# Kernel tuning notes

Hardware: AMD Instinct MI355X
Metric: run time of the kernel (lower is better)

The kernel has to match this reference:

```python
"""Hybrid diffusion / flow-matching backbone: DEPTH=2 post-norm (DeepNorm) adaLN layers over latent tokens.

Inputs:
  x     (BATCH, SEQ, D_MODEL)      noisy latent tokens (flattened grid, GRID_W columns)
  c     (BATCH, D_MODEL)           per-sample conditioning vector
  ctx   (BATCH, CTX_LEN, D_MODEL)  context tokens, an un-noised prefix sharing the layer weights
  c_ctx (D_MODEL,)                 learned constant conditioning vector for context tokens
Output:
  (BATCH, SEQ, D_MODEL) latent stream after the two layers.

Every layer: macaron half-step SwiGLU -> token mixing -> macaron half-step SwiGLU, each as
x <- LayerNorm(alpha*x + w*gate*f(adaLN(x))).
Even layer mixing: multi-scale pooling head groups (A) + windowed GQA with sinks and context keys (B),
from one combined input projection and one output projection.
Odd layer mixing: grouped 2-D Fourier mixing (C) followed by a linear map.
"""
import jax, jax.numpy as jnp
from jax import lax

D_MODEL = 1024
BATCH = 8
SEQ = 8192
DEPTH = 2

GRID_W = 64
CTX_LEN = 256
N_EVEN = (DEPTH + 1) // 2
N_ODD = DEPTH // 2
POOL_GROUPS = 4
POOL_WINDOWS = (2, 4, 8, 16)
POOL_DIM = D_MODEL // 2
POOL_GDIM = POOL_DIM // POOL_GROUPS
HEAD_DIM = 64
N_Q_HEADS = (D_MODEL // 2) // HEAD_DIM
N_KV_HEADS = 2
GQA_GROUP = N_Q_HEADS // N_KV_HEADS
Q_DIM = N_Q_HEADS * HEAD_DIM
KV_DIM = N_KV_HEADS * HEAD_DIM
WINDOW = 128
BLOCK = 128
ROPE_BASE = 10000.0
ROPE_HALF = HEAD_DIM // 2
IN_DIM = POOL_DIM + Q_DIM + 2 * KV_DIM
MIX_DIM = POOL_DIM + Q_DIM
FOURIER_GROUPS = 4
FOURIER_GDIM = D_MODEL // FOURIER_GROUPS
D_FF = 2816
N_MOD = 9
ALPHA = (2 * DEPTH) ** 0.25
BETA = (8 * DEPTH) ** -0.25
LN_EPS = 1e-5


def layer_norm(x, g=None, b=None):
    x32 = x.astype(jnp.float32)
    mu = jnp.mean(x32, axis=-1, keepdims=True)
    var = jnp.mean(jnp.square(x32 - mu), axis=-1, keepdims=True)
    y = (x32 - mu) * lax.rsqrt(var + LN_EPS)
    if g is not None:
        y = y * g.astype(jnp.float32) + b.astype(jnp.float32)
    return y.astype(x.dtype)


def modulate(x, shift, scale):
    return layer_norm(x) * (1 + scale) + shift


def swiglu(h, w1, w3, w2):
    return (jax.nn.silu(h @ w1) * (h @ w3)) @ w2


def rotate(t, ang):
    cos = jnp.cos(ang)[:, None, :].astype(t.dtype)
    sin = jnp.sin(ang)[:, None, :].astype(t.dtype)
    t1, t2 = jnp.split(t, 2, axis=-1)
    return jnp.concatenate([t1 * cos - t2 * sin, t1 * sin + t2 * cos], axis=-1)


def rope_2d(t, ang_row, ang_col):
    return jnp.concatenate([rotate(t[..., :ROPE_HALF], ang_row), rotate(t[..., ROPE_HALF:], ang_col)], axis=-1)


def pool_mixer(p, w_pool, pool_scale):
    b_, L, _ = p.shape
    p32 = p.astype(jnp.float32).reshape(b_, L, POOL_GROUPS, POOL_GDIM)
    csum = jnp.concatenate([jnp.zeros_like(p32[:, :1]), jnp.cumsum(p32, axis=1)], axis=1)
    t = jnp.arange(L)
    outs = []
    for g, w in enumerate(POOL_WINDOWS):
        lo = jnp.clip(t - w // 2, 0, L)
        hi = jnp.clip(t + w // 2, 0, L)
        cs = csum[:, :, g]
        win_sum = jnp.take(cs, hi, axis=1) - jnp.take(cs, lo, axis=1)
        mean = win_sum / (hi - lo).astype(jnp.float32)[None, :, None]
        outs.append((mean - p32[:, :, g]).astype(p.dtype) @ w_pool[g])
    return jnp.concatenate(outs, axis=-1) * pool_scale


def banded_gqa(q, k, v, k_ctx, v_ctx, sinks):
    b_, L = q.shape[:2]
    nb = L // BLOCK
    scale = HEAD_DIM ** -0.5
    qb = q.reshape(b_, nb, BLOCK, N_KV_HEADS, GQA_GROUP, HEAD_DIM)

    def band(t):
        tp = jnp.pad(t, ((0, 0), (BLOCK, BLOCK), (0, 0), (0, 0))).reshape(b_, nb + 2, BLOCK, N_KV_HEADS, HEAD_DIM)
        return jnp.concatenate([tp[:, :-2], tp[:, 1:-1], tp[:, 2:]], axis=2)

    kb, vb = band(k), band(v)
    s_loc = jnp.einsum('bnqhgd,bnkhd->bnhgqk', qb, kb).astype(jnp.float32) * scale
    s_ctx = jnp.einsum('bnqhgd,bchd->bnhgqc', qb, k_ctx).astype(jnp.float32) * scale
    qi = jnp.arange(BLOCK)[:, None]
    ki = jnp.arange(3 * BLOCK)[None, :]
    key_pos = jnp.arange(nb)[:, None, None] * BLOCK - BLOCK + ki[None]
    valid = (jnp.abs(ki - BLOCK - qi) <= WINDOW)[None] & (key_pos >= 0) & (key_pos < L)
    s_loc = jnp.where(valid[None, :, None, None], s_loc, -jnp.inf)
    sink = sinks.astype(jnp.float32).reshape(1, 1, N_KV_HEADS, GQA_GROUP, 1, 1)
    m = jnp.maximum(jnp.maximum(jnp.max(s_loc, axis=-1, keepdims=True), jnp.max(s_ctx, axis=-1, keepdims=True)), sink)
    e_loc = jnp.exp(s_loc - m)
    e_ctx = jnp.exp(s_ctx - m)
    denom = jnp.sum(e_loc, axis=-1, keepdims=True) + jnp.sum(e_ctx, axis=-1, keepdims=True) + jnp.exp(sink - m)
    out = (jnp.einsum('bnhgqk,bnkhd->bnhgqd', e_loc, vb.astype(jnp.float32))
           + jnp.einsum('bnhgqc,bchd->bnhgqd', e_ctx, v_ctx.astype(jnp.float32))) / denom
    out = jnp.transpose(out, (0, 1, 4, 2, 3, 5)).astype(q.dtype)
    return out.reshape(b_, L, Q_DIM)


def mixer_pool_attn(h, h_ctx, w_in, w_pool, pool_scale, sinks, w_out, ang_row, ang_col):
    b_, L, _ = h.shape
    u = h @ w_in
    p, q, k, v = jnp.split(u, [POOL_DIM, POOL_DIM + Q_DIM, POOL_DIM + Q_DIM + KV_DIM], axis=-1)
    kv_ctx = h_ctx @ w_in[:, POOL_DIM + Q_DIM:]
    k_ctx, v_ctx = jnp.split(kv_ctx, 2, axis=-1)
    n_ctx = h_ctx.shape[1]
    q = rope_2d(q.reshape(b_, L, N_Q_HEADS, HEAD_DIM), ang_row, ang_col)
    k = rope_2d(k.reshape(b_, L, N_KV_HEADS, HEAD_DIM), ang_row, ang_col)
    v = v.reshape(b_, L, N_KV_HEADS, HEAD_DIM)
    k_ctx = k_ctx.reshape(b_, n_ctx, N_KV_HEADS, HEAD_DIM)
    v_ctx = v_ctx.reshape(b_, n_ctx, N_KV_HEADS, HEAD_DIM)
    a = pool_mixer(p, w_pool, pool_scale)
    o = banded_gqa(q, k, v, k_ctx, v_ctx, sinks)
    return jnp.concatenate([a, o], axis=-1) @ w_out


def fourier_mixer(h, w_out):
    b_, L, _ = h.shape
    hg = h.astype(jnp.float32).reshape(b_, L, FOURIER_GROUPS, FOURIER_GDIM)
    f = jnp.fft.fft2(hg, axes=(1, 3), norm='ortho').real
    return f.reshape(b_, L, D_MODEL).astype(h.dtype) @ w_out


def setup_inputs(seed: int = 0) -> dict:
    key = jax.random.key(seed)
    ks = jax.random.split(key, 20)

    def nrm(k, shape, s):
        return jax.random.normal(k, shape, jnp.float32) * s

    return {
        'x': nrm(ks[0], (BATCH, SEQ, D_MODEL), 1.0),
        'c': nrm(ks[1], (BATCH, D_MODEL), 1.0),
        'ctx': nrm(ks[2], (BATCH, CTX_LEN, D_MODEL), 1.0),
        'c_ctx': nrm(ks[3], (D_MODEL,), 1.0),
        'ada_w': nrm(ks[4], (DEPTH, D_MODEL, N_MOD * D_MODEL), 0.5 * D_MODEL ** -0.5),
        'ada_b': nrm(ks[5], (DEPTH, N_MOD * D_MODEL), 0.02),
        'ln_g': 1.0 + nrm(ks[6], (DEPTH, 3, D_MODEL), 0.02),
        'ln_b': nrm(ks[7], (DEPTH, 3, D_MODEL), 0.02),
        'ffn1_w1': nrm(ks[8], (DEPTH, D_MODEL, D_FF), D_MODEL ** -0.5),
        'ffn1_w3': nrm(ks[9], (DEPTH, D_MODEL, D_FF), D_MODEL ** -0.5),
        'ffn1_w2': nrm(ks[10], (DEPTH, D_FF, D_MODEL), BETA * D_FF ** -0.5),
        'ffn2_w1': nrm(ks[11], (DEPTH, D_MODEL, D_FF), D_MODEL ** -0.5),
        'ffn2_w3': nrm(ks[12], (DEPTH, D_MODEL, D_FF), D_MODEL ** -0.5),
        'ffn2_w2': nrm(ks[13], (DEPTH, D_FF, D_MODEL), BETA * D_FF ** -0.5),
        'mix_w_in': nrm(ks[14], (N_EVEN, D_MODEL, IN_DIM), D_MODEL ** -0.5),
        'pool_w': nrm(ks[15], (N_EVEN, POOL_GROUPS, POOL_GDIM, POOL_GDIM), POOL_GDIM ** -0.5),
        'pool_scale': 1.0 + nrm(ks[16], (N_EVEN, POOL_DIM), 0.02),
        'attn_sinks': nrm(ks[17], (N_EVEN, N_Q_HEADS), 0.5),
        'mix_w_out': nrm(ks[18], (N_EVEN, MIX_DIM, D_MODEL), BETA * MIX_DIM ** -0.5),
        'fourier_w_out': nrm(ks[19], (N_ODD, D_MODEL, D_MODEL), BETA * D_MODEL ** -0.5),
    }


def reference(x, c, ctx, c_ctx, ada_w, ada_b, ln_g, ln_b, ffn1_w1, ffn1_w3, ffn1_w2, ffn2_w1, ffn2_w3, ffn2_w2,
              mix_w_in, pool_w, pool_scale, attn_sinks, mix_w_out, fourier_w_out):
    L = x.shape[1]
    ROWS = L // GRID_W
    row = jnp.repeat(jnp.arange(ROWS), GRID_W).astype(jnp.float32)
    col = jnp.tile(jnp.arange(GRID_W), ROWS).astype(jnp.float32)
    freqs = ROPE_BASE ** (-jnp.arange(0, ROPE_HALF, 2, dtype=jnp.float32) / ROPE_HALF)
    ang_row = row[:, None] * freqs[None]
    ang_col = col[:, None] * freqs[None]
    silu_c = jax.nn.silu(c)
    silu_cc = jax.nn.silu(c_ctx)
    for l in range(DEPTH):
        mod = (silu_c @ ada_w[l] + ada_b[l])[:, None, :]
        sh1, sc1, g1, sh2, sc2, g2, sh3, sc3, g3 = jnp.split(mod, N_MOD, axis=-1)
        y = swiglu(modulate(x, sh1, sc1), ffn1_w1[l], ffn1_w3[l], ffn1_w2[l])
        x = layer_norm(ALPHA * x + 0.5 * g1 * y, ln_g[l, 0], ln_b[l, 0])
        if l % 2 == 0:
            e = l // 2
            mod_c = (silu_cc @ ada_w[l][:, :5 * D_MODEL] + ada_b[l][:5 * D_MODEL])[None, None, :]
            csh1, csc1, cg1, csh2, csc2 = jnp.split(mod_c, 5, axis=-1)
            yc = swiglu(modulate(ctx, csh1, csc1), ffn1_w1[l], ffn1_w3[l], ffn1_w2[l])
            ctx = layer_norm(ALPHA * ctx + 0.5 * cg1 * yc, ln_g[l, 0], ln_b[l, 0])
            mix = mixer_pool_attn(modulate(x, sh2, sc2), modulate(ctx, csh2, csc2), mix_w_in[e], pool_w[e],
                                  pool_scale[e], attn_sinks[e], mix_w_out[e], ang_row, ang_col)
        else:
            mix = fourier_mixer(modulate(x, sh2, sc2), fourier_w_out[l // 2])
        x = layer_norm(ALPHA * x + g2 * mix, ln_g[l, 1], ln_b[l, 1])
        y = swiglu(modulate(x, sh3, sc3), ffn2_w1[l], ffn2_w3[l], ffn2_w2[l])
        x = layer_norm(ALPHA * x + 0.5 * g3 * y, ln_g[l, 2], ln_b[l, 2])
    return x
```

## Files before the change

### kernel.hip

```cpp
#include <hip/hip_runtime.h>
#include <hip/hip_cooperative_groups.h>
#include <cstdio>
#include <cstdint>
namespace cg = cooperative_groups;

#ifndef CHK
#define CHK 0
#endif

#define LAS __attribute__((address_space(3)))
typedef unsigned short bf16_t;
typedef short bf16x8 __attribute__((ext_vector_type(8)));
typedef short s16x4 __attribute__((ext_vector_type(4)));
typedef float f32x4 __attribute__((ext_vector_type(4)));
typedef float f32x2 __attribute__((ext_vector_type(2)));
typedef unsigned u32x4 __attribute__((ext_vector_type(4)));
typedef unsigned u32x2 __attribute__((ext_vector_type(2)));

constexpr int D = 1024, NBATCH = 8, SEQ = 8192, MLAT = NBATCH * SEQ, NCTX = 256, MCTX = NBATCH * NCTX, MR = MLAT + MCTX;
constexpr int DFF = 2816, NUP = 2 * DFF, INDIM = 1280;
constexpr float ALPHA = 1.41421356237f, LN_EPS = 1e-5f, LOG2E = 1.44269504089f;
constexpr size_t MiB = 1u << 20;
constexpr size_t WS_CTL = 0, WS_MOD = 1 * MiB, WS_ROPE = 2 * MiB, WS_WCH = 2 * MiB + 65536, WS_WA = WS_WCH + 262144, WS_WC = WS_WA + 131072, WS_WPBD = 3 * MiB;
constexpr size_t WS_WUP = 4 * MiB, WUP_SZ = (size_t)NUP * D * 2, WS_WDN = 48 * MiB, WDN_SZ = (size_t)D * DFF * 2, WS_WIN = 70 * MiB, WS_WOUT = 73 * MiB, WS_WF = 75 * MiB;
// ... 196 lines not shown

struct EpiPool {
    static constexpr bool PERM = true;
    bf16_t* O; const float* scale;
    __device__ __forceinline__ void operator()(const Acc& acc, const Unit& u, int wr, int wc, int fr, int fq) const {
        const int row0 = u.pm * 256 + wr * 64 + fr, col0 = u.pn * 256 + wc * 32 + 8 * fq;
#pragma unroll
        for (int bj = 0; bj < 2; ++bj) {
            const f32x4 s0 = *(const f32x4*)(scale + col0 + bj * 128), s1 = *(const f32x4*)(scale + col0 + bj * 128 + 4);
#pragma unroll
            for (int ai = 0; ai < 2; ++ai)
#pragma unroll
                for (int m = 0; m < 4; ++m) { const f32x4 v0 = acc[ai][bj][m][0] * s0, v1 = acc[ai][bj][m][1] * s1;
                    u32x4 w; w.x = cvt_pk_bf16(v0[0], v0[1]); w.y = cvt_pk_bf16(v0[2], v0[3]); w.z = cvt_pk_bf16(v1[0], v1[1]); w.w = cvt_pk_bf16(v1[2], v1[3]);
                    *(u32x4*)(O + (size_t)(row0 + ai * 128 + m * 16) * D + col0 + bj * 128) = w; }
        }
    }
};

struct F1Order { int G, c;
    __device__ bool next(int i, Unit& u) const { const int id = i * G + c; if (id >= 2048) return false; u.pm = id & 1; u.pn = id >> 1;
        const int j = u.pn & 31, g = (u.pn >> 5) & 3, b = u.pn >> 7; u.aoff = (size_t)u.pm * 256 * 256 * 2; u.boff = (((size_t)b * SEQ + 2 * j) * D + g * 256) * 2; return true; } };
struct EpiF1 {
    static constexpr bool PERM = false;
    bf16_t* Yt;
    __device__ __forceinline__ void operator()(const Acc& acc, const Unit& u, int wr, int wc, int fr, int fq) const {
        const int j = u.pn & 31, g = (u.pn >> 5) & 3, b = u.pn >> 7, ri = u.pm;
#pragma unroll
        for (int ai = 0; ai < 2; ++ai)
#pragma unroll
            for (int m = 0; m < 4; ++m) { const int cp = ai * 128 + wr * 64 + m * 16 + fr;
#pragma unroll
                for (int bj = 0; bj < 2; ++bj)
#pragma unroll
                    for (int n = 0; n < 2; ++n) { const int t2 = 2 * j + bj, t1 = 32 * wc + 16 * n + 4 * fq; const f32x4 v = acc[ai][bj][m][n];
                        u32x2 w; w.x = cvt_pk_bf16(v[0], v[1]); w.y = cvt_pk_bf16(v[2], v[3]);
                        *(u32x2*)(Yt + ((((size_t)(g * 256 + cp) * 8 + b) * 64 + t2) * 2 + ri) * 128 + t1) = w; } }
    }
};
struct FAOrder { int G, c;
    __device__ bool next(int i, Unit& u) const { const int id = i * G + c; if (id >= 2048) return false; u.pm = 0; u.pn = id; u.aoff = 0; u.boff = (size_t)id * 256 * 512; return true; } };
struct EpiFA {
    static constexpr bool PERM = false;
    bf16_t* Ut;
    __device__ __forceinline__ void operator()(const Acc& acc, const Unit& u, int wr, int wc, int fr, int fq) const {
        const int b4 = u.pn & 1, cp = (u.pn >> 1) & 255, g = u.pn >> 9;
#pragma unroll
        for (int m = 0; m < 4; ++m) { const int k1 = wr * 64 + m * 16 + fr;
#pragma unroll
            for (int n = 0; n < 2; ++n) { const int t2 = 32 * (wc & 1) + 16 * n + 4 * fq; f32x4 cs, sn; int kk = k1; asm volatile("" : "+v"(kk) :: "memory");
#pragma unroll
                for (int e = 0; e < 4; ++e) { const float rev = (float)(kk * (t2 + e)) * (1.0f / 8192.0f); cs[e] = __builtin_amdgcn_cosf(rev); sn[e] = __builtin_amdgcn_sinf(rev); }
#pragma unroll
                for (int bj = 0; bj < 2; ++bj) { const int b = 4 * b4 + 2 * bj + (wc >> 1); const f32x4 ur = acc[0][bj][m][n], ui = acc[1][bj][m][n];
                    const f32x4 orr = ur * cs + ui * sn, oi = ui * cs - ur * sn;
                    bf16_t* p = Ut + ((((((size_t)(g * 8 + b) * 32 + (kk >> 2)) * 256 + cp) * 4 + (kk & 3)) * 2) * 64) + t2;
                    u32x2 w; w.x = cvt_pk_bf16(orr[0], orr[1]); w.y = cvt_pk_bf16(orr[2], orr[3]); *(u32x2*)p = w;
                    w.x = cvt_pk_bf16(oi[0], oi[1]); w.y = cvt_pk_bf16(oi[2], oi[3]); *(u32x2*)(p + 64) = w; }
                asm volatile("" ::: "memory"); } }
    }
};
struct FCOrder { int G, c;
    __device__ bool next(int i, Unit& u) const { const int id = i * G + c; if (id >= 1024) return false; u.pm = 0; u.pn = id; u.aoff = 0; u.boff = (size_t)id * 256 * 1024; return true; } };
struct EpiFC {
    static constexpr bool PERM = false;
    bf16_t* F;
    __device__ __forceinline__ void operator()(const Acc& acc, const Unit& u, int wr, int wc, int fr, int fq) const {
        const int k1hi = u.pn & 31, b = (u.pn >> 5) & 7, g = u.pn >> 8;
#pragma unroll
        for (int ai = 0; ai < 2; ++ai)
#pragma unroll
            for (int m = 0; m < 4; ++m) { const int k1l = 2 * ai + wr, k2 = 16 * m + fr, tok = 4 * k1hi + k1l + 128 * k2;
#pragma unroll
                for (int bj = 0; bj < 2; ++bj)
#pragma unroll
                    for (int n = 0; n < 2; ++n) { const int cp = 128 * bj + 32 * wc + 16 * n + 4 * fq; const f32x4 v = acc[ai][bj][m][n];
                        u32x2 w; w.x = cvt_pk_bf16(v[0], v[1]); w.y = cvt_pk_bf16(v[2], v[3]);
                        *(u32x2*)(F + ((size_t)b * SEQ + tok) * D + g * 256 + cp) = w; } }
    }
};
struct Ctx {
    LAS unsigned char* lds; int tid, lane, wave, G, bid;
};
#define LDS_WAIT() asm volatile("s_waitcnt lgkmcnt(0)" ::: "memory")

__device__ __forceinline__ void transpose_item(const float* W, int K, int N, bf16_t* WT, int ldo, int k0, int n0, int orow0, LAS float* scr, int lane) {
#pragma unroll 8
    for (int i = 0; i < 32; ++i) { const int kk = 2 * i + (lane >> 5); scr[kk * 33 + (lane & 31)] = W[(size_t)(k0 + kk) * N + n0 + (lane & 31)]; }
    LDS_WAIT(); asm volatile("" ::: "memory");
    const int c = lane & 7;
#pragma unroll
    for (int j = 0; j < 4; ++j) { const int n = (lane >> 3) + 8 * j; const LAS float* s = scr + (8 * c) * 33 + n;
        u32x4 o; o.x = pk2(s[0 * 33], s[1 * 33]); o.y = pk2(s[2 * 33], s[3 * 33]); o.z = pk2(s[4 * 33], s[5 * 33]); o.w = pk2(s[6 * 33], s[7 * 33]);
        *(u32x4*)(WT + (size_t)(orow0 + n) * ldo + k0 + 8 * c) = o; }
    LDS_WAIT(); asm volatile("" ::: "memory");
}

struct In {
    const float *x, *c, *ctx, *c_ctx, *ada_w, *ada_b, *ln_g, *ln_b, *f1w1, *f1w3, *f1w2, *f2w1, *f2w3, *f2w2, *w_in, *pool_w, *pool_scale, *sinks, *w_out, *fw_out;
};

__device__ __forceinline__ void p0_mod(const Ctx& X, const In& I, float* MOD) {
    LAS float* S = (LAS float*)X.lds;
    LAS float* R = (LAS float*)(X.lds + 9 * 1024 * 4);
    if (X.bid >= 288) return;
    for (int i = X.tid; i < 9 * 1024; i += 512) { const float v = i < 8 * 1024 ? I.c[i] : I.c_ctx[i - 8 * 1024]; S[i] = v / (1.0f + __expf(-v)); }
    __syncthreads();
    for (int item = X.bid; item < 288; item += X.G) {
        const int l = item / 144, n = (item % 144) * 64 + (X.tid & 63), ks = X.tid >> 6;
        float a[9];
#pragma unroll
        for (int b = 0; b < 9; ++b) a[b] = 0.f;
        const float* w = I.ada_w + (size_t)l * D * 9 * D + n;
        for (int k = ks * 128; k < ks * 128 + 128; ++k) { const float wv = w[(size_t)k * 9 * D];
#pragma unroll
            for (int b = 0; b < 9; ++b) a[b] += S[b * 1024 + k] * wv; }
#pragma unroll
        for (int b = 0; b < 9; ++b) R[(ks * 9 + b) * 64 + (X.tid & 63)] = a[b];
        __syncthreads();
        for (int o = X.tid; o < 9 * 64; o += 512) { const int b = o >> 6, cc = o & 63; float s = 0.f;
#pragma unroll
            for (int k2 = 0; k2 < 8; ++k2) s += R[(k2 * 9 + b) * 64 + cc];
            const int nn = (item % 144) * 64 + cc; MOD[((size_t)l * 9 + b) * 9 * D + nn] = s + I.ada_b[(size_t)l * 9 * D + nn]; }
        __syncthreads();
    }
}
__device__ __forceinline__ void p0_weights(const Ctx& X, const In& I, const float* const* inp, unsigned char* ws) {
    LAS float* scr = (LAS float*)(X.lds + 65536 + X.wave * 8704);
    const int gw = X.bid * 8 + X.wave, NGW = X.G * 8;
    constexpr int I_UP = 16 * 88, I_DN = 44 * 32, I_IN = 16 * 40, I_SQ = 16 * 32;
    constexpr int NITEMS = 8 * I_UP + 4 * I_DN + I_IN + 2 * I_SQ;
    for (int it = gw; it < NITEMS; it += NGW) {
        int r = it;
        if (r < 8 * I_UP) { const int which = r / I_UP, q = r % I_UP, kb = q / 88, nb = q % 88, lf = which >> 1, w13 = which & 1;
            const float* src = inp[8 + 3 * (lf & 1) + w13] + (size_t)(lf >> 1) * D * DFF;
            const int n0 = nb * 32; transpose_item(src, D, DFF, (bf16_t*)(ws + WS_WUP + (size_t)lf * WUP_SZ), D, kb * 64, n0, (n0 >> 7) * 256 + w13 * 128 + (n0 & 127), scr, X.lane); continue; }
        r -= 8 * I_UP;
        if (r < 4 * I_DN) { const int lf = r / I_DN, q = r % I_DN, kb = q / 32, nb = q % 32;
            const float* src = inp[10 + 3 * (lf & 1)] + (size_t)(lf >> 1) * DFF * D;
            transpose_item(src, DFF, D, (bf16_t*)(ws + WS_WDN + (size_t)lf * WDN_SZ), DFF, kb * 64, nb * 32, nb * 32, scr, X.lane); continue; }
        r -= 4 * I_DN;
        if (r < I_IN) { const int kb = r / 40, nb = r % 40; transpose_item(I.w_in, D, INDIM, (bf16_t*)(ws + WS_WIN), D, kb * 64, nb * 32, nb * 32, scr, X.lane); continue; }
        r -= I_IN;
        if (r < I_SQ) { const int kb = r / 32, nb = r % 32; transpose_item(I.w_out, D, D, (bf16_t*)(ws + WS_WOUT), D, kb * 64, nb * 32, nb * 32, scr, X.lane); continue; }
        r -= I_SQ;
        { const int kb = r / 32, nb = r % 32; transpose_item(I.fw_out, D, D, (bf16_t*)(ws + WS_WF), D, kb * 64, nb * 32, nb * 32, scr, X.lane); }
    }
    const int gt = X.bid * 512 + X.tid, NGT = X.G * 512;
    bf16_t* Wp = (bf16_t*)(ws + WS_WPBD);
    for (int i = gt; i < 512 * 512; i += NGT) { const int n = i >> 9, k = i & 511; Wp[i] = ((n >> 7) == (k >> 7)) ? (bf16_t)f2bf(I.pool_w[((size_t)(n >> 7) * 128 + (k & 127)) * 128 + (n & 127)]) : (bf16_t)0; }
    bf16_t* Wch = (bf16_t*)(ws + WS_WCH);
    for (int i = gt; i < 512 * 256; i += NGT) { const int m = i >> 8, c = i & 255, cp = m & 255, ri = m >> 8; const float rev = (float)((c * cp) & 255) * (1.0f / 256.0f);
        const float v = ri ? -__builtin_amdgcn_sinf(rev) : __builtin_amdgcn_cosf(rev); Wch[i] = (bf16_t)f2bf(v * 0.0625f); }
    bf16_t* WA = (bf16_t*)(ws + WS_WA);
    for (int i = gt; i < 256 * 256; i += NGT) { const int m = i >> 8, kk = i & 255, ro = m >> 7, k1 = m & 127, ri = kk >> 7, t1 = kk & 127; const float rev = (float)((k1 * t1) & 127) * (1.0f / 128.0f);
        const float cs = __builtin_amdgcn_cosf(rev), sn = __builtin_amdgcn_sinf(rev); const float v = (ro == ri) ? cs : (ro == 0 ? sn : -sn); WA[i] = (bf16_t)f2bf(v * 0.08838834764f); }
    bf16_t* WC = (bf16_t*)(ws + WS_WC);
    for (int i = gt; i < 256 * 512; i += NGT) { const int m = i >> 9, kk = i & 511, k1l = m >> 6, k2 = m & 63, k1lp = kk >> 7, ri = (kk >> 6) & 1, t2 = kk & 63; const float rev = (float)((k2 * t2) & 63) * (1.0f / 64.0f);
        const float v = (k1l == k1lp) ? (ri ? __builtin_amdgcn_sinf(rev) : __builtin_amdgcn_cosf(rev)) * 0.125f : 0.f; WC[i] = (bf16_t)f2bf(v); }
    float* cosT = (float*)(ws + WS_ROPE); float* sinT = cosT + 2048;
    for (int i = gt; i < 2048; i += NGT) { const int pos = i >> 4, jj = i & 15; const float freq = __builtin_amdgcn_exp2f(-(float)jj * (13.2877123795f / 16.0f));
        const float ang = (float)pos * freq, rev = ang * 0.15915494309f, fr_ = rev - floorf(rev); cosT[i] = __builtin_amdgcn_cosf(fr_); sinT[i] = __builtin_amdgcn_sinf(fr_); }
}

template <bool AFF, bool MODU>
__device__ __forceinline__ void row_pass(const Ctx& X, int nrows, const float* zin_lat, const float* zin_ctx, float* xout, const float* lng, const float* lnb, const float* shv, const float* scv, bf16_t* H) {
    int lane_ = threadIdx.x & 63; asm volatile("" : "+v"(lane_)); const int lane = lane_;
    const int gw = X.bid * 8 + X.wave, NGW = X.G * 8;
    for (int row = gw; row < nrows; row += NGW) {
        const float* zr = row < MLAT ? zin_lat + (size_t)row * D : zin_ctx + (size_t)(row - MLAT) * D;
        f32x4 v[4]; float s = 0.f;
#pragma unroll
        for (int j = 0; j < 4; ++j) { v[j] = *(const f32x4*)(zr + 4 * lane + 256 * j); s += (v[j][0] + v[j][1]) + (v[j][2] + v[j][3]); }
        if (AFF) {
            const float mean = wave_sum(s) * (1.f / D); float s2 = 0.f;
#pragma unroll
            for (int j = 0; j < 4; ++j) { v[j] = v[j] - mean; s2 += (v[j][0] * v[j][0] + v[j][1] * v[j][1]) + (v[j][2] * v[j][2] + v[j][3] * v[j][3]); }
            const float rstd = 1.0f / sqrtf(wave_sum(s2) * (1.f / D) + LN_EPS);
            s = 0.f;
#pragma unroll
            for (int j = 0; j < 4; ++j) { const f32x4 gg = *(const f32x4*)(lng + 4 * lane + 256 * j), bb = *(const f32x4*)(lnb + 4 * lane + 256 * j);
                v[j] = v[j] * rstd * gg + bb; *(f32x4*)(xout + (size_t)row * D + 4 * lane + 256 * j) = v[j]; s += (v[j][0] + v[j][1]) + (v[j][2] + v[j][3]); }
        }
        if (MODU) {
            const int bb = row < MLAT ? (row >> 13) : 8;
            const float mean = wave_sum(s) * (1.f / D); float s2 = 0.f;
#pragma unroll
            for (int j = 0; j < 4; ++j) { v[j] = v[j] - mean; s2 += (v[j][0] * v[j][0] + v[j][1] * v[j][1]) + (v[j][2] * v[j][2] + v[j][3] * v[j][3]); }
            const float rstd = 1.0f / sqrtf(wave_sum(s2) * (1.f / D) + LN_EPS);
#pragma unroll
            for (int j = 0; j < 4; ++j) { const f32x4 sh = *(const f32x4*)(shv + (size_t)bb * 9 * D + 4 * lane + 256 * j), sc = *(const f32x4*)(scv + (size_t)bb * 9 * D + 4 * lane + 256 * j);
                const f32x4 o = v[j] * rstd * (sc + 1.0f) + sh; u32x2 w; w.x = pk2(o[0], o[1]); w.y = pk2(o[2], o[3]);
                *(u32x2*)(H + (size_t)row * D + 4 * lane + 256 * j) = w; }
        }
    }
}

__device__ __forceinline__ void pool_diff(const Ctx& X, const bf16_t* U, bf16_t* PD) {
    int tid_ = threadIdx.x; asm volatile("" : "+v"(tid_));
    const int gt = X.bid * 512 + tid_, NGT = X.G * 512;
    for (int item = gt; item < MLAT * 64; item += NGT) {
        const int row = item >> 6, c0 = (item & 63) * 8, g = c0 >> 7, hw = 1 << g, t = row & (SEQ - 1);
        const int lo = (t - hw) < 0 ? 0 : (t - hw), hi = (t + hw) > SEQ ? SEQ : (t + hw);
        float a[8];
#pragma unroll
        for (int e = 0; e < 8; ++e) a[e] = 0.f;
        const bf16_t* base = U + (size_t)(row - t) * INDIM + c0;
        for (int tt = lo; tt < hi; ++tt) { const u32x4 w = *(const u32x4*)(base + (size_t)tt * INDIM);
#pragma unroll
            for (int e = 0; e < 4; ++e) { a[2 * e] += bf2f(w[e]); a[2 * e + 1] += bf2f(w[e] >> 16); } }
        const float inv = 1.0f / (float)(hi - lo);
        const u32x4 sw = *(const u32x4*)(base + (size_t)t * INDIM); u32x4 o;
#pragma unroll
        for (int e = 0; e < 4; ++e) o[e] = pk2(a[2 * e] * inv - bf2f(sw[e]), a[2 * e + 1] * inv - bf2f(sw[e] >> 16));
        *(u32x4*)(PD + (size_t)row * 512 + c0) = o;
    }
}

__device__ __forceinline__ void attn_phase(const Ctx& X, const bf16_t* U, bf16_t* AO, const float* sinks) {
    int tid_ = threadIdx.x; asm volatile("" : "+v"(tid_));
    const int wid = X.wave, lane = tid_ & 63, fr = lane & 15, fq = lane >> 4;
    LAS bf16_t* Ks = (LAS bf16_t*)X.lds;
    LAS bf16_t* Vt = (LAS bf16_t*)(X.lds + 128 * 72 * 2);
    const float SC = 0.125f * LOG2E;
    for (int unit = X.bid; unit < 2048; unit += X.G) {
        const int half = unit & 1, blk = (unit >> 1) & 63, hkv = (unit >> 7) & 1, b = unit >> 8;
        const int hq = hkv * 4 + (wid >> 1), qi0 = half * 64 + (wid & 1) * 32;
        const size_t qrow0 = (size_t)b * SEQ + blk * 128 + qi0;
        float m_run[2], l_run[2]; f32x4 o[2][4];
        const float sk = sinks[hq] * LOG2E;
#pragma unroll
        for (int qg = 0; qg < 2; ++qg) { m_run[qg] = sk; l_run[qg] = 1.0f;
#pragma unroll
            for (int db = 0; db < 4; ++db) o[qg][db] = (f32x4){0.f, 0.f, 0.f, 0.f}; }
#pragma unroll 1
        for (int c = 0; c < 5; ++c) {
            if ((c == 0 && blk == 0) || (c == 2 && blk == 63)) continue;
            const size_t krow0 = c < 3 ? (size_t)b * SEQ + (size_t)(blk - 1 + c) * 128 : (size_t)MLAT + b * NCTX + (c - 3) * 128;
            __syncthreads();
#pragma unroll
            for (int i = 0; i < 2; ++i) { const int p = tid_ + 512 * i, key = p >> 3, dp = p & 7;
                const bf16_t* src = U + (krow0 + key) * INDIM + 1024 + hkv * 64 + 8 * dp;
                const u32x4 kv = *(const u32x4*)src, vv = *(const u32x4*)(src + 128);
                *(LAS u32x4*)(Ks + key * 72 + 8 * dp) = kv;
#pragma unroll
                for (int e = 0; e < 4; ++e) { Vt[(8 * dp + 2 * e) * 136 + key] = (bf16_t)(vv[e] & 0xffffu); Vt[(8 * dp + 2 * e + 1) * 136 + key] = (bf16_t)(vv[e] >> 16); } }
            __syncthreads();
            f32x4 s[2][8];
            bf16x8 qf[2][2];
#pragma unroll
            for (int qg = 0; qg < 2; ++qg)
#pragma unroll
                for (int ks = 0; ks < 2; ++ks) qf[qg][ks] = *(const bf16x8*)(U + (qrow0 + 16 * qg + fr) * INDIM + 512 + hq * 64 + 32 * ks + 8 * fq);
#pragma unroll
            for (int kb = 0; kb < 8; ++kb) {
                const bf16x8 k0 = *(const LAS bf16x8*)(Ks + (16 * kb + fr) * 72 + 8 * fq), k1 = *(const LAS bf16x8*)(Ks + (16 * kb + fr) * 72 + 32 + 8 * fq);
#pragma unroll
                for (int qg = 0; qg < 2; ++qg) { f32x4 z = (f32x4){0.f, 0.f, 0.f, 0.f};
                    z = __builtin_amdgcn_mfma_f32_16x16x32_bf16(k0, qf[qg][0], z, 0, 0, 0); s[qg][kb] = __builtin_amdgcn_mfma_f32_16x16x32_bf16(k1, qf[qg][1], z, 0, 0, 0); }
            }
#pragma unroll
            for (int qg = 0; qg < 2; ++qg) {
                const int q_idx = qi0 + 16 * qg + fr; float mx = -INFINITY;
#pragma unroll
                for (int kb = 0; kb < 8; ++kb)
#pragma unroll
                    for (int e = 0; e < 4; ++e) { const int k_idx = 16 * kb + 4 * fq + e; float v = s[qg][kb][e] * SC;
                        const bool valid = (c == 0) ? (k_idx >= q_idx) : ((c == 2) ? (k_idx <= q_idx) : true);
                        v = valid ? v : -INFINITY; s[qg][kb][e] = v; mx = fmaxf(mx, v); }
                mx = fmaxf(mx, __shfl_xor(mx, 16)); mx = fmaxf(mx, __shfl_xor(mx, 32));
                const float m_new = fmaxf(m_run[qg], mx), alpha = __builtin_amdgcn_exp2f(m_run[qg] - m_new); m_run[qg] = m_new;
                float rs = 0.f;
#pragma unroll
                for (int kb = 0; kb < 8; ++kb)
#pragma unroll
                    for (int e = 0; e < 4; ++e) { const float p = __builtin_amdgcn_exp2f(s[qg][kb][e] - m_new); s[qg][kb][e] = p; rs += p; }
                rs += __shfl_xor(rs, 16); rs += __shfl_xor(rs, 32);
                l_run[qg] = l_run[qg] * alpha + rs;
#pragma unroll
                for (int db = 0; db < 4; ++db) o[qg][db] = o[qg][db] * alpha;
            }
#pragma unroll
            for (int kg = 0; kg < 4; ++kg) {
                bf16x8 pf[2];
#pragma unroll
                for (int qg = 0; qg < 2; ++qg) { u32x4 w; w.x = cvt_pk_bf16(s[qg][2 * kg][0], s[qg][2 * kg][1]); w.y = cvt_pk_bf16(s[qg][2 * kg][2], s[qg][2 * kg][3]);
                    w.z = cvt_pk_bf16(s[qg][2 * kg + 1][0], s[qg][2 * kg + 1][1]); w.w = cvt_pk_bf16(s[qg][2 * kg + 1][2], s[qg][2 * kg + 1][3]); pf[qg] = __builtin_bit_cast(bf16x8, w); }
#pragma unroll
                for (int db = 0; db < 4; ++db) {
                    const LAS bf16_t* vp = Vt + (16 * db + fr) * 136 + 32 * kg + 4 * fq;
                    const u32x2 v0 = *(const LAS u32x2*)vp, v1 = *(const LAS u32x2*)(vp + 16);
                    u32x4 vw; vw.x = v0.x; vw.y = v0.y; vw.z = v1.x; vw.w = v1.y; const bf16x8 vf = __builtin_bit_cast(bf16x8, vw);
#pragma unroll
                    for (int qg = 0; qg < 2; ++qg) o[qg][db] = __builtin_amdgcn_mfma_f32_16x16x32_bf16(vf, pf[qg], o[qg][db], 0, 0, 0);
                }
            }
        }
#pragma unroll
        for (int qg = 0; qg < 2; ++qg) { const float inv = 1.0f / l_run[qg]; bf16_t* op = AO + (qrow0 + 16 * qg + fr) * D + 512 + hq * 64 + 4 * fq;
#pragma unroll
            for (int db = 0; db < 4; ++db) { const f32x4 v = o[qg][db] * inv; u32x2 w; w.x = cvt_pk_bf16(v[0], v[1]); w.y = cvt_pk_bf16(v[2], v[3]); *(u32x2*)(op + 16 * db) = w; } }
    }
}
struct Args { const float* in[20]; float* out; unsigned char* ws; };
__device__ __forceinline__ const float* ld_in(const Args& a, int i) { asm volatile("" : "+s"(i)); return a.in[i]; }
__device__ __forceinline__ unsigned char* ld_ws(const Args& a) { int z = 0; asm volatile("" : "+s"(z)); return (&a.ws)[z]; }
__device__ __forceinline__ float* ld_out(const Args& a) { int z = 0; asm volatile("" : "+s"(z)); return (&a.out)[z]; }
constexpr int LDS_BYTES = 147456;

__global__ void __launch_bounds__(512, 2) fwd_kernel(Args args) {
    extern __shared__ __attribute__((aligned(16))) unsigned char lds_raw[];
    cg::grid_group grid = cg::this_grid();
    Ctx X; X.lds = (LAS unsigned char*)lds_raw; X.tid = threadIdx.x; X.lane = X.tid & 63; X.wave = __builtin_amdgcn_readfirstlane(X.tid >> 6); X.G = gridDim.x; X.bid = blockIdx.x;
#define INP(i) ld_in(args, (i))
#define WSP() ld_ws(args)
#define MOD ((float*)(WSP() + WS_MOD))
#define Z ((float*)(WSP() + WS_Z))
#define H ((bf16_t*)(WSP() + WS_H))
#define HID ((bf16_t*)(WSP() + WS_HID))
#define UIN ((bf16_t*)(WSP() + WS_UIN))
#define PD ((bf16_t*)(WSP() + WS_PD))
#define AO ((bf16_t*)(WSP() + WS_AO))
#define YT ((bf16_t*)(WSP() + WS_YT))
#define UT ((bf16_t*)(WSP() + WS_UT))
#define FB ((bf16_t*)(WSP() + WS_F))
#define MODP(l, chunk) (MOD + ((size_t)(l) * 81 + (chunk)) * D)
#define SYNC() grid.sync()

    { In I; I.c = INP(1); I.c_ctx = INP(3); I.ada_w = INP(4); I.ada_b = INP(5); I.w_in = INP(14); I.pool_w = INP(15); I.w_out = INP(18); I.fw_out = INP(19);
      p0_mod(X, I, MOD); p0_weights(X, I, args.in, WSP()); }
    SYNC();
    row_pass<false, true>(X, MR, INP(0), INP(2), nullptr, nullptr, nullptr, MODP(0, 0), MODP(0, 1), H);
    SYNC();

#pragma unroll 1
    for (int s = 0; s < 4; ++s) {
        const int l = s >> 1, f = s & 1, Mrows = (s == 0) ? MR : MLAT;
        { pg8::Gemm g{H, (const bf16_t*)(WSP() + WS_WUP + (size_t)s * WUP_SZ), D, 2048u, 2048u, (size_t)128 * 2048, (size_t)128 * 2048};
          pg8::StdOrder S; S.init(Mrows, NUP, X.G, X.bid, (size_t)256 * 2048, (size_t)256 * 2048);
          EpiSwiglu E{HID}; pg8::gemm_phase(X.lds, g, S, E); }
        SYNC();
        { pg8::Gemm g{HID, (const bf16_t*)(WSP() + WS_WDN + (size_t)s * WDN_SZ), DFF, 5632u, 5632u, (size_t)128 * 5632, (size_t)128 * 5632};
          pg8::StdOrder S; S.init(Mrows, D, X.G, X.bid, (size_t)256 * 5632, (size_t)256 * 5632);
          EpiResid E{s == 0 ? INP(0) : Z, s == 0 ? INP(2) : Z + (size_t)MLAT * D, Z, MODP(l, f ? 8 : 2), 0.5f}; pg8::gemm_phase(X.lds, g, S, E); }
        SYNC();
        if (s == 3) { row_pass<true, false>(X, MLAT, Z, Z, ld_out(args), INP(6) + (size_t)(l * 3 + 2) * D, INP(7) + (size_t)(l * 3 + 2) * D, nullptr, nullptr, nullptr); break; }
        { const int j = f ? 2 : 0; const int ml = (s == 1) ? 1 : l, mc = (s == 1) ? 0 : 3;
          row_pass<true, true>(X, Mrows, Z, Z + (size_t)MLAT * D, Z, INP(6) + (size_t)(l * 3 + j) * D, INP(7) + (size_t)(l * 3 + j) * D, MODP(ml, mc), MODP(ml, mc + 1), H); }
        SYNC();
        if (f == 1) continue;
        if (l == 0) {
            { pg8::Gemm g{H, (const bf16_t*)(WSP() + WS_WIN), D, 2048u, 2048u, (size_t)128 * 2048, (size_t)128 * 2048};
              pg8::StdOrder S; S.init(MR, INDIM, X.G, X.bid, (size_t)256 * 2048, (size_t)256 * 2048);
              EpiRope E{UIN, (const float*)(WSP() + WS_ROPE), (const float*)(WSP() + WS_ROPE) + 2048}; pg8::gemm_phase(X.lds, g, S, E); }
            SYNC();
            pool_diff(X, UIN, PD);
            attn_phase(X, UIN, AO, INP(17));
            SYNC();
            { pg8::Gemm g{PD, (const bf16_t*)(WSP() + WS_WPBD), 512, 1024u, 1024u, (size_t)128 * 1024, (size_t)128 * 1024};
              pg8::StdOrder S; S.init(MLAT, 512, X.G, X.bid, (size_t)256 * 1024, (size_t)256 * 1024);
              EpiPool E{AO, INP(16)}; pg8::gemm_phase(X.lds, g, S, E); }
            SYNC();
            { pg8::Gemm g{AO, (const bf16_t*)(WSP() + WS_WOUT), D, 2048u, 2048u, (size_t)128 * 2048, (size_t)128 * 2048};
              pg8::StdOrder S; S.init(MLAT, D, X.G, X.bid, (size_t)256 * 2048, (size_t)256 * 2048);
              EpiResid E{Z, Z, Z, MODP(0, 5), 1.0f}; pg8::gemm_phase(X.lds, g, S, E); }
        } else {
            { pg8::Gemm g{(const bf16_t*)(WSP() + WS_WCH), H, 256, 512u, 131072u, (size_t)128 * 512, (size_t)2048};
              F1Order S{X.G, X.bid}; EpiF1 E{YT}; pg8::gemm_phase(X.lds, g, S, E); }
            SYNC();
            { pg8::Gemm g{(const bf16_t*)(WSP() + WS_WA), YT, 256, 512u, 512u, (size_t)128 * 512, (size_t)128 * 512};
              FAOrder S{X.G, X.bid}; EpiFA E{UT}; pg8::gemm_phase(X.lds, g, S, E); }
            SYNC();
            { pg8::Gemm g{(const bf16_t*)(WSP() + WS_WC), UT, 512, 1024u, 1024u, (size_t)128 * 1024, (size_t)128 * 1024};
              FCOrder S{X.G, X.bid}; EpiFC E{FB}; pg8::gemm_phase(X.lds, g, S, E); }
            SYNC();
            { pg8::Gemm g{FB, (const bf16_t*)(WSP() + WS_WF), D, 2048u, 2048u, (size_t)128 * 2048, (size_t)128 * 2048};
              pg8::StdOrder S; S.init(MLAT, D, X.G, X.bid, (size_t)256 * 2048, (size_t)256 * 2048);
              EpiResid E{Z, Z, Z, MODP(1, 5), 1.0f}; pg8::gemm_phase(X.lds, g, S, E); }
        }
        SYNC();
        row_pass<true, true>(X, MLAT, Z, Z, Z, INP(6) + (size_t)(l * 3 + 1) * D, INP(7) + (size_t)(l * 3 + 1) * D, MODP(l, 6), MODP(l, 7), H);
        SYNC();
    }
}

extern "C" void kernel_launch(void* const* d_in, const int* in_sizes, int n_in, void* d_out, int out_size, void* d_ws, size_t ws_size, hipStream_t stream) {
    static int grid = 0;
    if (grid == 0) {
        if (n_in != 20 || out_size != MLAT * D || ws_size < WS_END) { fprintf(stderr, "kernel_launch: unexpected problem: n_in %d out %d ws %zu (need %zu)\n", n_in, out_size, ws_size, (size_t)WS_END); grid = -1; return; }
        int dev = 0, cus = 0, per_cu = 0;
        (void)hipGetDevice(&dev); (void)hipDeviceGetAttribute(&cus, hipDeviceAttributeMultiprocessorCount, dev);
        (void)hipFuncSetAttribute((const void*)fwd_kernel, hipFuncAttributeMaxDynamicSharedMemorySize, LDS_BYTES);
        (void)hipOccupancyMaxActiveBlocksPerMultiprocessor(&per_cu, (const void*)fwd_kernel, 512, LDS_BYTES);
        if (per_cu < 1) per_cu = 1;
        grid = cus * per_cu;
        fprintf(stderr, "kernel_launch: %d CUs x %d = grid %d\n", cus, per_cu, grid);
    }
    if (grid < 0) return;
    Args a{};
    for (int i = 0; i < 20; ++i) a.in[i] = (const float*)d_in[i];
    a.out = (float*)d_out; a.ws = (unsigned char*)d_ws;
    void* kargs[] = {&a};
    hipError_t e = hipLaunchCooperativeKernel((const void*)fwd_kernel, dim3(grid), dim3(512), kargs, LDS_BYTES, stream);
    if (e != hipSuccess) fprintf(stderr, "kernel_launch: cooperative launch failed: %s (grid %d)\n", hipGetErrorString(e), grid);
}
```

Baseline: 7.697 ms.

## Replace cooperative grid sync with hierarchical per-XCD atomic barrier

Replaces grid.sync() between phases with a two-level barrier: blocks first arrive on a per-XCD counter, then one leader per XCD arrives on a top-level counter and releases its local blocks. This aims to cut cross-die atomic traffic and barrier latency on the multi-XCD GPU. It adds a workspace memset before each launch, spin timeouts, and PROBE macros that can repeat phases for timing experiments (off by default). The scheme depends on hardware XCC id reads and on correct counter reset between launches.

```diff
diff --git a/kernel.hip b/kernel.hip
--- a/kernel.hip
+++ b/kernel.hip
@@ -522,11 +522,76 @@
             for (int db = 0; db < 4; ++db) { const f32x4 v = o[qg][db] * inv; u32x2 w; w.x = cvt_pk_bf16(v[0], v[1]); w.y = cvt_pk_bf16(v[2], v[3]); *(u32x2*)(op + 16 * db) = w; } }
     }
 }
+
+#define XB_TMO      128
+#define XB_XCNT(j)  (256  + 64 * (j))
+#define XB_XSUB(j)  (1280 + 64 * (j))
+#define XB_XGEN(j)  (2304 + 64 * (j))
+#define XB_TOP      3328
+#define XB_TOPGEN   3392
+#define XCD_BAR_WORDS 3456
+#define XB_SPIN_CAP (1u << 18)
+__device__ __forceinline__ unsigned xb_ld(unsigned* p)              { return __hip_atomic_load(p, __ATOMIC_RELAXED, __HIP_MEMORY_SCOPE_AGENT); }
+__device__ __forceinline__ unsigned xb_add(unsigned* p, unsigned v) { return __hip_atomic_fetch_add(p, v, __ATOMIC_RELAXED, __HIP_MEMORY_SCOPE_AGENT); }
+__device__ __forceinline__ unsigned xb_xcc_id() { return (unsigned)__builtin_amdgcn_s_getreg((3 << 11) | 20) & 0xFu; }
+#define XB_SPIN(cond, bar) do { unsigned _sp = 0; while (cond) { __builtin_amdgcn_s_sleep(1); \
+    if ((++_sp & 255u) == 0u) { if (xb_ld(&(bar)[XB_TMO])) break; if (_sp > XB_SPIN_CAP) { atomicAdd(&(bar)[XB_TMO], 1u); break; } } } } while (0)
+struct XcdBarrier { unsigned* bar; unsigned x; volatile LAS unsigned* st; };
+__device__ __forceinline__ XcdBarrier xcd_barrier_post(unsigned* bar, volatile LAS unsigned* st) {
+    XcdBarrier b; b.bar = bar; b.x = xb_xcc_id(); b.st = st;
+    if (threadIdx.x == 0) (void)xb_add(&bar[XB_XCNT(b.x)], 1u);
+    return b;
+}
+__device__ __forceinline__ void xcd_barrier_complete(unsigned* bar, unsigned x, unsigned& nloc, unsigned& nx) {
+    const unsigned G = gridDim.x * gridDim.y * gridDim.z;
+    unsigned sum, cnt, mine, sp = 0u;
+    for (;;) {
+        sum = 0u; cnt = 0u; mine = 0u;
+#pragma unroll
+        for (unsigned j = 0; j < 16; ++j) { const unsigned c = xb_ld(&bar[XB_XCNT(j)]); sum += c; cnt += (c > 0u) ? 1u : 0u; mine = (j == x) ? c : mine; }
+        if (sum == G) break;
+        __builtin_amdgcn_s_sleep(1);
+        if ((++sp & 255u) == 0u) { if (xb_ld(&bar[XB_TMO])) break; if (sp > XB_SPIN_CAP) { atomicAdd(&bar[XB_TMO], 1u); break; } }
+    }
+    nloc = mine > 0u ? mine : 1u; nx = cnt > 0u ? cnt : 1u;
+}
+__device__ __forceinline__ void xcd_barrier(const XcdBarrier& b) {
+    asm volatile("s_waitcnt vmcnt(0)" ::: "memory");
+    __syncthreads();
+    if (threadIdx.x == 0) {
+        unsigned* bar = b.bar;
+        __builtin_amdgcn_s_waitcnt(0);
+        unsigned nloc = b.st[0], nx = b.st[1];
+        if (nloc == 0u) { xcd_barrier_complete(bar, b.x, nloc, nx); b.st[0] = nloc; b.st[1] = nx; }
+        const unsigned old = xb_add(&bar[XB_XSUB(b.x)], 1u);
+        const unsigned gen = old / nloc;
+        if (old + 1u == (gen + 1u) * nloc) {
+            __builtin_amdgcn_fence(__ATOMIC_RELEASE, "agent");
+            asm volatile("s_waitcnt vmcnt(0)" ::: "memory");
+            const unsigned og = xb_add(&bar[XB_TOP], 1u);
+            const unsigned tg = og / nx;
+            if (og + 1u == (tg + 1u) * nx) xb_add(&bar[XB_TOPGEN], 1u);
+            else XB_SPIN(xb_ld(&bar[XB_TOPGEN]) == tg, bar);
+            __builtin_amdgcn_fence(__ATOMIC_ACQUIRE, "agent");
+            xb_add(&bar[XB_XGEN(b.x)], 1u);
+            asm volatile("s_waitcnt vmcnt(0)" ::: "memory");
+        } else {
+            XB_SPIN(xb_ld(&bar[XB_XGEN(b.x)]) == gen, bar);
+            __builtin_amdgcn_fence(__ATOMIC_ACQUIRE, "agent");
+            asm volatile("s_waitcnt vmcnt(0)" ::: "memory");
+        }
+    }
+    __syncthreads();
+}
 struct Args { const float* in[20]; float* out; unsigned char* ws; };
 __device__ __forceinline__ const float* ld_in(const Args& a, int i) { asm volatile("" : "+s"(i)); return a.in[i]; }
 __device__ __forceinline__ unsigned char* ld_ws(const Args& a) { int z = 0; asm volatile("" : "+s"(z)); return (&a.ws)[z]; }
 __device__ __forceinline__ float* ld_out(const Args& a) { int z = 0; asm volatile("" : "+s"(z)); return (&a.out)[z]; }
 constexpr int LDS_BYTES = 147456;
+#ifndef PROBE
+#define PROBE 0
+#endif
+#define REP(k) _Pragma("unroll 1") for (int rep_ = 0; rep_ < ((PROBE == (k)) ? 2 : 1); ++rep_)
 
 __global__ void __launch_bounds__(512, 2) fwd_kernel(Args args) {
     extern __shared__ __attribute__((aligned(16))) unsigned char lds_raw[];
@@ -545,26 +610,29 @@
 #define UT ((bf16_t*)(WSP() + WS_UT))
 #define FB ((bf16_t*)(WSP() + WS_F))
 #define MODP(l, chunk) (MOD + ((size_t)(l) * 81 + (chunk)) * D)
-#define SYNC() grid.sync()
-
-    { In I; I.c = INP(1); I.c_ctx = INP(3); I.ada_w = INP(4); I.ada_b = INP(5); I.w_in = INP(14); I.pool_w = INP(15); I.w_out = INP(18); I.fw_out = INP(19);
+#define SYNC() do { xcd_barrier(bar); if (PROBE == 4) xcd_barrier(bar); } while (0)
+
+    if (X.tid < 2) ((volatile LAS unsigned*)(X.lds + 147456 - 64))[X.tid] = 0u;
+    __syncthreads();
+    const XcdBarrier bar = xcd_barrier_post((unsigned*)(WSP() + WS_CTL + 16384), (volatile LAS unsigned*)(X.lds + 147456 - 64));
+    REP(5) { In I; I.c = INP(1); I.c_ctx = INP(3); I.ada_w = INP(4); I.ada_b = INP(5); I.w_in = INP(14); I.pool_w = INP(15); I.w_out = INP(18); I.fw_out = INP(19);
       p0_mod(X, I, MOD); p0_weights(X, I, args.in, WSP()); }
-    SYNC();
-    row_pass<false, true>(X, MR, INP(0), INP(2), nullptr, nullptr, nullptr, MODP(0, 0), MODP(0, 1), H);
+    grid.sync();
+    REP(5) row_pass<false, true>(X, MR, INP(0), INP(2), nullptr, nullptr, nullptr, MODP(0, 0), MODP(0, 1), H);
     SYNC();
 
 #pragma unroll 1
     for (int s = 0; s < 4; ++s) {
         const int l = s >> 1, f = s & 1, Mrows = (s == 0) ? MR : MLAT;
-        { pg8::Gemm g{H, (const bf16_t*)(WSP() + WS_WUP + (size_t)s * WUP_SZ), D, 2048u, 2048u, (size_t)128 * 2048, (size_t)128 * 2048};
+        REP(2) { pg8::Gemm g{H, (const bf16_t*)(WSP() + WS_WUP + (size_t)s * WUP_SZ), D, 2048u, 2048u, (size_t)128 * 2048, (size_t)128 * 2048};
           pg8::StdOrder S; S.init(Mrows, NUP, X.G, X.bid, (size_t)256 * 2048, (size_t)256 * 2048);
           EpiSwiglu E{HID}; pg8::gemm_phase(X.lds, g, S, E); }
         SYNC();
-        { pg8::Gemm g{HID, (const bf16_t*)(WSP() + WS_WDN + (size_t)s * WDN_SZ), DFF, 5632u, 5632u, (size_t)128 * 5632, (size_t)128 * 5632};
+        _Pragma("unroll 1") for (int rep_ = 0; rep_ < ((PROBE == 7 && s == 0) ? 2 : 1); ++rep_) { pg8::Gemm g{HID, (const bf16_t*)(WSP() + WS_WDN + (size_t)s * WDN_SZ), DFF, 5632u, 5632u, (size_t)128 * 5632, (size_t)128 * 5632};
           pg8::StdOrder S; S.init(Mrows, D, X.G, X.bid, (size_t)256 * 5632, (size_t)256 * 5632);
           EpiResid E{s == 0 ? INP(0) : Z, s == 0 ? INP(2) : Z + (size_t)MLAT * D, Z, MODP(l, f ? 8 : 2), 0.5f}; pg8::gemm_phase(X.lds, g, S, E); }
         SYNC();
-        if (s == 3) { row_pass<true, false>(X, MLAT, Z, Z, ld_out(args), INP(6) + (size_t)(l * 3 + 2) * D, INP(7) + (size_t)(l * 3 + 2) * D, nullptr, nullptr, nullptr); break; }
+        if (s == 3) { REP(8) row_pass<true, false>(X, MLAT, Z, Z, ld_out(args), INP(6) + (size_t)(l * 3 + 2) * D, INP(7) + (size_t)(l * 3 + 2) * D, nullptr, nullptr, nullptr); break; }
         { const int j = f ? 2 : 0; const int ml = (s == 1) ? 1 : l, mc = (s == 1) ? 0 : 3;
           row_pass<true, true>(X, Mrows, Z, Z + (size_t)MLAT * D, Z, INP(6) + (size_t)(l * 3 + j) * D, INP(7) + (size_t)(l * 3 + j) * D, MODP(ml, mc), MODP(ml, mc + 1), H); }
         SYNC();
@@ -574,8 +642,8 @@
               pg8::StdOrder S; S.init(MR, INDIM, X.G, X.bid, (size_t)256 * 2048, (size_t)256 * 2048);
               EpiRope E{UIN, (const float*)(WSP() + WS_ROPE), (const float*)(WSP() + WS_ROPE) + 2048}; pg8::gemm_phase(X.lds, g, S, E); }
             SYNC();
-            pool_diff(X, UIN, PD);
-            attn_phase(X, UIN, AO, INP(17));
+            REP(1) { pool_diff(X, UIN, PD);
+            attn_phase(X, UIN, AO, INP(17)); }
             SYNC();
             { pg8::Gemm g{PD, (const bf16_t*)(WSP() + WS_WPBD), 512, 1024u, 1024u, (size_t)128 * 1024, (size_t)128 * 1024};
               pg8::StdOrder S; S.init(MLAT, 512, X.G, X.bid, (size_t)256 * 1024, (size_t)256 * 1024);
@@ -585,13 +653,13 @@
               pg8::StdOrder S; S.init(MLAT, D, X.G, X.bid, (size_t)256 * 2048, (size_t)256 * 2048);
               EpiResid E{Z, Z, Z, MODP(0, 5), 1.0f}; pg8::gemm_phase(X.lds, g, S, E); }
         } else {
-            { pg8::Gemm g{(const bf16_t*)(WSP() + WS_WCH), H, 256, 512u, 131072u, (size_t)128 * 512, (size_t)2048};
+            REP(6) { pg8::Gemm g{(const bf16_t*)(WSP() + WS_WCH), H, 256, 512u, 131072u, (size_t)128 * 512, (size_t)2048};
               F1Order S{X.G, X.bid}; EpiF1 E{YT}; pg8::gemm_phase(X.lds, g, S, E); }
             SYNC();
-            { pg8::Gemm g{(const bf16_t*)(WSP() + WS_WA), YT, 256, 512u, 512u, (size_t)128 * 512, (size_t)128 * 512};
+            REP(6) { pg8::Gemm g{(const bf16_t*)(WSP() + WS_WA), YT, 256, 512u, 512u, (size_t)128 * 512, (size_t)128 * 512};
               FAOrder S{X.G, X.bid}; EpiFA E{UT}; pg8::gemm_phase(X.lds, g, S, E); }
             SYNC();
-            { pg8::Gemm g{(const bf16_t*)(WSP() + WS_WC), UT, 512, 1024u, 1024u, (size_t)128 * 1024, (size_t)128 * 1024};
+            REP(6) { pg8::Gemm g{(const bf16_t*)(WSP() + WS_WC), UT, 512, 1024u, 1024u, (size_t)128 * 1024, (size_t)128 * 1024};
               FCOrder S{X.G, X.bid}; EpiFC E{FB}; pg8::gemm_phase(X.lds, g, S, E); }
             SYNC();
             { pg8::Gemm g{FB, (const bf16_t*)(WSP() + WS_WF), D, 2048u, 2048u, (size_t)128 * 2048, (size_t)128 * 2048};
@@ -617,6 +685,7 @@
         fprintf(stderr, "kernel_launch: %d CUs x %d = grid %d\n", cus, per_cu, grid);
     }
     if (grid < 0) return;
+    if (hipMemsetAsync((char*)d_ws + WS_CTL, 0, 1 << 20, stream) != hipSuccess) { fprintf(stderr, "kernel_launch: memset failed\n"); return; }
     Args a{};
     for (int i = 0; i < 20; ++i) a.in[i] = (const float*)d_in[i];
     a.out = (float*)d_out; a.ws = (unsigned char*)d_ws;
```

New measurement: 7.313 ms. 1.05x faster.
